# Kernel tuning notes

Hardware: AMD Instinct MI355X
Metric: run time of the kernel (lower is better)

## Reference

```python
"""Hybrid decoder block: parallel head groups (stick-breaking attention heads + multi-scale
causal pooling channel groups) sharing one combined input projection and one output
projection, followed by a dense SwiGLU FFN. Both sub-layers use sandwich RMSNorm and
adaLN shift/scale/gate conditioning from a per-sequence vector c.

Inputs:  x (BATCH, SEQ, D_MODEL), c (BATCH, D_MODEL), per-layer weights stacked on a DEPTH axis.
Output:  (BATCH, SEQ, D_MODEL)
"""
import math
import jax, jax.numpy as jnp
from jax import lax

D_MODEL = 1024
BATCH = 16
SEQ = 2048
DEPTH = 1

MIX_WIDTH = D_MODEL
SB_WIDTH = D_MODEL // 2
SB_HEADS = 8
SB_HEAD_DIM = SB_WIDTH // SB_HEADS
POOL_WIDTH = MIX_WIDTH - SB_WIDTH
POOL_WINDOWS = (2, 4, 8, 16)
POOL_GROUPS = len(POOL_WINDOWS)
POOL_GROUP_DIM = POOL_WIDTH // POOL_GROUPS
IN_WIDTH = 3 * SB_WIDTH + POOL_WIDTH
D_FF = -(-8 * D_MODEL // (3 * 256)) * 256
Q_BLOCK = 128
N_MOD = 6
EPS = 1e-6


def rmsnorm(x, g):
    xf = x.astype(jnp.float32)
    y = xf * lax.rsqrt(jnp.mean(xf * xf, axis=-1, keepdims=True) + EPS)
    return (y * g.astype(jnp.float32)).astype(x.dtype)


def stick_breaking_attention(q, k, v):
    """q, k, v: (B, H, S, dh). Strictly causal stick-breaking attention, 128-query blocks.
    logA[t,s] = logsigmoid(z_ts) + sum_{s<j<t} logsigmoid(-z_tj), z = q.k / sqrt(dh)."""
    S = q.shape[2]
    inv_sqrt = 1.0 / math.sqrt(q.shape[-1])
    outs = []
    for i in range(S // Q_BLOCK):
        L = (i + 1) * Q_BLOCK
        qb = q[:, :, i * Q_BLOCK:L].astype(jnp.float32)
        kb = k[:, :, :L].astype(jnp.float32)
        vb = v[:, :, :L].astype(jnp.float32)
        z = jnp.einsum('bhqd,bhkd->bhqk', qb, kb) * inv_sqrt
        t_idx = i * Q_BLOCK + jnp.arange(Q_BLOCK)[:, None]
        s_idx = jnp.arange(L)[None, :]
        mask = s_idx < t_idx
        log1m = jnp.where(mask, -jax.nn.softplus(z), 0.0)
        after = lax.cumsum(log1m, axis=3, reverse=True) - log1m
        logw = jax.nn.log_sigmoid(z) + after
        w = jnp.where(mask, jnp.exp(jnp.where(mask, logw, 0.0)), 0.0)
        outs.append(jnp.einsum('bhqk,bhkd->bhqd', w, vb))
    return jnp.concatenate(outs, axis=2).astype(v.dtype)


def pooling_mixer(u, w_pool, pool_scale):
    """u: (B, S, POOL_WIDTH). Group g takes the trailing mean over POOL_WINDOWS[g]
    positions (cumulative-sum form, shorter window at the start) minus the token itself,
    then a per-group linear map and a per-channel scale."""
    B, S, P = u.shape
    uf = u.astype(jnp.float32)
    cs = jnp.concatenate([jnp.zeros((B, 1, P), jnp.float32), jnp.cumsum(uf, axis=1)], axis=1)
    t = jnp.arange(S)
    parts = []
    for g, win in enumerate(POOL_WINDOWS):
        sl = slice(g * POOL_GROUP_DIM, (g + 1) * POOL_GROUP_DIM)
        lo = jnp.maximum(t + 1 - win, 0)
        cnt = (t + 1 - lo).astype(jnp.float32)
        csg = cs[..., sl]
        mean = (csg[:, 1:] - csg[:, lo]) / cnt[None, :, None]
        parts.append(mean - uf[..., sl])
    pooled = jnp.stack(parts, axis=2)
    y = jnp.einsum('bsgc,gcd->bsgd', pooled, w_pool.astype(jnp.float32)).reshape(B, S, P)
    return (y * pool_scale.astype(jnp.float32)).astype(u.dtype)


def setup_inputs(seed: int = 0) -> dict:
    key = jax.random.key(seed)
    ks = jax.random.split(key, 16)
    f32 = jnp.float32

    def nrm(k, shape, fan_in):
        return jax.random.normal(k, shape, f32) * fan_in ** -0.5

    def gain(k):
        return 1.0 + 0.05 * jax.random.normal(k, (DEPTH, D_MODEL), f32)

    return {
        "x": jax.random.normal(ks[0], (BATCH, SEQ, D_MODEL), f32),
        "c": jax.random.normal(ks[1], (BATCH, D_MODEL), f32),
        "w_cond": nrm(ks[2], (DEPTH, D_MODEL, N_MOD * D_MODEL), D_MODEL),
        "b_cond": 0.01 * jax.random.normal(ks[3], (DEPTH, N_MOD * D_MODEL), f32),
        "g_mix_pre": gain(ks[4]),
        "g_mix_post": gain(ks[5]),
        "w_in": nrm(ks[6], (DEPTH, D_MODEL, IN_WIDTH), D_MODEL),
        "w_pool": nrm(ks[7], (DEPTH, POOL_GROUPS, POOL_GROUP_DIM, POOL_GROUP_DIM), POOL_GROUP_DIM),
        "pool_scale": 1.0 + 0.1 * jax.random.normal(ks[8], (DEPTH, POOL_WIDTH), f32),
        "w_out": nrm(ks[9], (DEPTH, MIX_WIDTH, D_MODEL), MIX_WIDTH),
        "g_ffn_pre": gain(ks[10]),
        "g_ffn_post": gain(ks[11]),
        "w_gate": nrm(ks[12], (DEPTH, D_MODEL, D_FF), D_MODEL),
        "w_up": nrm(ks[13], (DEPTH, D_MODEL, D_FF), D_MODEL),
        "w_down": nrm(ks[14], (DEPTH, D_FF, D_MODEL), D_FF),
    }


def reference(x, c, w_cond, b_cond, g_mix_pre, g_mix_post, w_in, w_pool, pool_scale,
              w_out, g_ffn_pre, g_ffn_post, w_gate, w_up, w_down):
    B, S, D = x.shape
    for l in range(DEPTH):
        mod = jax.nn.silu(c) @ w_cond[l] + b_cond[l]
        shift_m, scale_m, gate_m, shift_f, scale_f, gate_f = [
            m[:, None, :] for m in jnp.split(mod, N_MOD, axis=-1)]

        h = rmsnorm(x, g_mix_pre[l]) * (1.0 + scale_m) + shift_m
        proj = h @ w_in[l]
        q, k, v, u = jnp.split(proj, [SB_WIDTH, 2 * SB_WIDTH, 3 * SB_WIDTH], axis=-1)
        to_heads = lambda a: a.reshape(B, S, SB_HEADS, SB_HEAD_DIM).transpose(0, 2, 1, 3)
        attn = stick_breaking_attention(to_heads(q), to_heads(k), to_heads(v))
        attn = attn.transpose(0, 2, 1, 3).reshape(B, S, SB_WIDTH)
        pool = pooling_mixer(u, w_pool[l], pool_scale[l])
        mix = jnp.concatenate([attn, pool], axis=-1) @ w_out[l]
        x = x + gate_m * rmsnorm(mix, g_mix_post[l])

        h = rmsnorm(x, g_ffn_pre[l]) * (1.0 + scale_f) + shift_f
        f = (jax.nn.silu(h @ w_gate[l]) * (h @ w_up[l])) @ w_down[l]
        x = x + gate_f * rmsnorm(f, g_ffn_post[l])
    return x
```

## Files before the change

kernel.hip:

```cpp
#include <hip/hip_runtime.h>
#include <hip/hip_cooperative_groups.h>
#include <cstdio>
#include <cstdint>
namespace cg = cooperative_groups;
namespace pg8 {
#define PG8_LAS __attribute__((address_space(3)))
typedef unsigned short bf16_t;
typedef short bf16x8 __attribute__((ext_vector_type(8)));
typedef float f32x4 __attribute__((ext_vector_type(4)));
typedef unsigned u32x4 __attribute__((ext_vector_type(4)));
constexpr int BM = 256, BK = 64, HALF = 128, HTB = HALF * BK * 2  , STAGE_BYTES = 8 * HTB, NXCD = 8, WGM = 8;

__host__ __device__ __forceinline__ int lds_byte(int r, int c) { const int st = (r >> 4) * 2 + (c >> 5), rr = r & 15, cc = c & 31, ob = rr * 64 + cc * 2; return st * 1024 + (ob ^ (((ob >> 9) & 1) << 5)); }
__host__ __device__ __forceinline__ void stage_rc(int b, int& R, int& C) { const int st = b / 1024, sb = b % 1024, swz = sb ^ (((sb >> 9) & 1) << 5); R = (st >> 1) * 16 + swz / 64; C = (st & 1) * 32 + (swz % 64) / 2; }
__host__ __device__ __forceinline__ int perm32(int rho) { const int n = rho >> 4, i = rho & 15; return 8 * (i >> 2) + 4 * n + (i & 3); }

struct Unit { int pm, pn; };
struct Gemm { const bf16_t* A; const bf16_t* Bt; int M, N, K; };

struct StaticOrder {
    int nM, nN, nwg, G, c;
    __host__ __device__ void init(int M, int N, int G_, int c_) { nM = M / BM; nN = N / BM; nwg = nM * nN; G = G_; c = c_; }
    __host__ __device__ bool next(int i, Unit& u) const {
        const long L = (long)i * G + c; if (L >= nwg) return false;
// ... 157 lines not shown
        for (int t = 0; t < nt; t += 2) {
            const bool last = (t == nt - 2);
            const char* a1 = cA + (size_t)(t + 1) * kstep;
            const char* a2 = last ? nA : cA + (size_t)(t + 2) * kstep; const char* b2 = last ? nB : cB + (size_t)(t + 2) * kstep;
            const char* a3 = a2 + kstep; const char* b3 = b2 + kstep;
            if (last && has_next) S.a_ready(nxt);
            if constexpr (SP2) {
            PG8_LDB(B0, 0, 0); PG8_LDB(B1, 0, 1); PG8_SCHED; PG8_LDA(At, 0, 0); PG8_STAGE(PG8_SA(1, 1), a1 + hstep, voffA);
            PG8_WAIT_V(8); PG8_WAIT_L(0); PG8_BAR; PG8_MMA(0, 0, At, B0); PG8_MMA(0, 1, At, B1); PG8_BAR; PG8_SCHED;
            PG8_LDA(At, 0, 1); PG8_STAGE(PG8_SB(0, 0), b2, voffB); PG8_STAGE(PG8_SB(0, 1), b2 + hstep, voffB); PG8_STAGE(PG8_SA(0, 0), a2, voffA);
            PG8_WAIT_V(8); PG8_WAIT_L(0); PG8_BAR; PG8_MMA(1, 0, At, B0); PG8_MMA(1, 1, At, B1); PG8_BAR; PG8_SCHED;
            PG8_LDB(B0, 1, 0); PG8_LDB(B1, 1, 1); PG8_SCHED; PG8_LDA(At, 1, 0); PG8_STAGE(PG8_SA(0, 1), a2 + hstep, voffA);
            PG8_WAIT_V(8); PG8_WAIT_L(0); PG8_BAR; PG8_MMA(0, 0, At, B0); PG8_MMA(0, 1, At, B1); PG8_BAR; PG8_SCHED;
            PG8_LDA(At, 1, 1); PG8_STAGE(PG8_SB(1, 0), b3, voffB); PG8_STAGE(PG8_SB(1, 1), b3 + hstep, voffB); PG8_STAGE(PG8_SA(1, 0), a3, voffA);
            PG8_WAIT_V(8); PG8_WAIT_L(0); PG8_BAR; PG8_MMA(1, 0, At, B0); PG8_MMA(1, 1, At, B1); PG8_BAR; PG8_SCHED;
            } else {
            PG8_LDB(B0, 0, 0); PG8_SCHED; PG8_LDA(At, 0, 0); PG8_STAGE(PG8_SA(1, 1), a1 + hstep, voffA);
            PG8_WAIT_L(8); PG8_BAR; PG8_WAIT_L(0); PG8_MMA(0, 0, At, B0); PG8_BAR; PG8_SCHED;
            PG8_LDB(B1, 0, 1); PG8_STAGE(PG8_SB(0, 0), b2, voffB);
            PG8_BAR; PG8_WAIT_L(0); PG8_MMA(0, 1, At, B1); PG8_BAR;
            PG8_LDA(At, 0, 1); PG8_STAGE(PG8_SA(0, 0), a2, voffA);
            PG8_BAR; PG8_WAIT_L(0); PG8_MMA(1, 0, At, B0); PG8_BAR; PG8_SCHED;
            PG8_STAGE(PG8_SB(0, 1), b2 + hstep, voffB);
            PG8_WAIT_V(6); PG8_BAR; PG8_MMA(1, 1, At, B1); PG8_BAR;
            PG8_LDB(B0, 1, 0); PG8_SCHED; PG8_LDA(At, 1, 0); PG8_STAGE(PG8_SA(0, 1), a2 + hstep, voffA);
            PG8_WAIT_L(8); PG8_BAR; PG8_WAIT_L(0); PG8_MMA(0, 0, At, B0); PG8_BAR; PG8_SCHED;
            PG8_LDB(B1, 1, 1); PG8_STAGE(PG8_SB(1, 0), b3, voffB);
            PG8_BAR; PG8_WAIT_L(0); PG8_MMA(0, 1, At, B1); PG8_BAR;
            PG8_LDA(At, 1, 1); PG8_STAGE(PG8_SA(1, 0), a3, voffA);
            PG8_BAR; PG8_WAIT_L(0); PG8_MMA(1, 0, At, B0); PG8_BAR; PG8_SCHED;
            PG8_STAGE(PG8_SB(1, 1), b3 + hstep, voffB);
            PG8_WAIT_V(6); PG8_BAR; PG8_MMA(1, 1, At, B1); PG8_BAR;
            }
        }
        if constexpr (ALIGN_EPI) { if (wr == 0) PG8_BAR; }
        if constexpr (!Epi::AFTER_DRAIN) { E(acc, cur, wr, wc, fr, fq); S.done(cur); }
        if (!has_next) break;
#pragma unroll
        for (int a = 0; a < 2; ++a)
#pragma unroll
            for (int b = 0; b < 2; ++b)
#pragma unroll
                for (int m = 0; m < 4; ++m)
#pragma unroll
                    for (int n = 0; n < 2; ++n) acc[a][b][m][n] = (f32x4){0.f, 0.f, 0.f, 0.f};
        cur = nxt; cA = nA; cB = nB; ++ui;
        if constexpr (ALIGN_EPI) { if (wr == 1) PG8_BAR; }
    }
    PG8_WAIT_V(0);
    if constexpr (!ALIGN_EPI) { if (wr == 0) PG8_BAR; }
    PG8_BAR;
    if constexpr (Epi::AFTER_DRAIN) { E.fused(acc, cur, wr, wc, fr, fq, lds, wid, lane); S.done(cur); }
#undef PG8_SA
#undef PG8_SB
#undef PG8_STAGE
#undef PG8_LDA
#undef PG8_LDB
#undef PG8_MMA
#undef PG8_WAIT_V
#undef PG8_WAIT_L
#undef PG8_BAR
#undef PG8_SCHED
}
}

#ifndef PG8_SP2
#define PG8_SP2 true
#endif
#ifndef PG8_ALIGN
#define PG8_ALIGN true
#endif

constexpr int BATCH = 16, SEQ = 2048, D = 1024, M = BATCH * SEQ;
constexpr int NH = 8, HD = 64, SBW = 512, PW = 512, DFF = 2816, NMOD = 6;
constexpr int PROJ_LD = 1536;
constexpr float EPS = 1e-6f;
constexpr float C2 = 0.125f * 1.4426950408889634f;
constexpr int NWAVES = 8;
#ifndef DUP
#define DUP 0
#endif
constexpr size_t MiB = 1u << 20;
constexpr size_t WS_MOD = 0;
constexpr size_t WS_CTL = 512 * 1024, CTL_BYTES = 16384;
constexpr size_t WS_WIN = 1 * MiB;
constexpr size_t WS_WO = 5 * MiB;
constexpr size_t WS_WGU = 7 * MiB;
constexpr size_t WS_WD = 18 * MiB;
constexpr size_t WS_H = 24 * MiB;
constexpr size_t WS_MIX = 88 * MiB;
constexpr size_t WS_PROJ = 152 * MiB;
constexpr size_t WS_VT = 248 * MiB;
constexpr size_t WS_CAT = 280 * MiB;
constexpr size_t WS_ACT = 152 * MiB;
constexpr size_t WS_X1 = 344 * MiB;
constexpr size_t WS_XB = 408 * MiB;
constexpr size_t WS_PART = 409 * MiB;
constexpr size_t WS_END = 416 * MiB;
static_assert(WS_ACT + (size_t)M * DFF * 2 <= WS_END, "ws map");
constexpr int LDS_BYTES = 147456;

#define GAS __attribute__((address_space(1)))
#define LAS __attribute__((address_space(3)))
typedef unsigned short bf16;
typedef unsigned v4u __attribute__((ext_vector_type(4)));
typedef unsigned v2u __attribute__((ext_vector_type(2)));
typedef float f32x4 __attribute__((ext_vector_type(4)));
typedef float f32x16 __attribute__((ext_vector_type(16)));
typedef short bf16x8 __attribute__((ext_vector_type(8)));
typedef float f32x2_t __attribute__((ext_vector_type(2))); typedef __bf16 bf16x2_t __attribute__((ext_vector_type(2)));
__device__ __forceinline__ unsigned pk2(float lo, float hi) { f32x2_t v = {lo, hi}; bf16x2_t b = __builtin_convertvector(v, bf16x2_t); return __builtin_bit_cast(unsigned, b); }
__device__ __forceinline__ float bf_lo(unsigned w) { return __uint_as_float(w << 16); }
__device__ __forceinline__ float bf_hi(unsigned w) { return __uint_as_float(w & 0xffff0000u); }
__device__ __forceinline__ float wave_sum(float v) {
#pragma unroll
    for (int o = 1; o < 64; o <<= 1) v += __shfl_xor(v, o);
    return v;
}

struct Params {
    const float *x, *c, *w_cond, *b_cond, *g_mix_pre, *g_mix_post, *w_in, *w_pool, *pool_scale, *w_out, *g_ffn_pre, *g_ffn_post, *w_gate, *w_up, *w_down;
    float* out; unsigned char* ws; int use_cg_sync; int pad;
};

__device__ __forceinline__ void transpose_item(const float* W, int ldw, bf16* WT, int ldt, int k0, int n0, int drow0, LAS float* scr, int lane) {
#pragma unroll
    for (int i = 0; i < 32; ++i) { const int kk = 2 * i + (lane >> 5); scr[kk * 33 + (lane & 31)] = __builtin_nontemporal_load(W + (size_t)(k0 + kk) * ldw + n0 + (lane & 31)); }
    asm volatile("s_waitcnt lgkmcnt(0)" ::: "memory");
    const int c = lane & 7;
#pragma unroll
    for (int j = 0; j < 4; ++j) { const int n = (lane >> 3) + 8 * j; const LAS float* s = scr + (8 * c) * 33 + n;
        v4u o; o.x = pk2(s[0 * 33], s[1 * 33]); o.y = pk2(s[2 * 33], s[3 * 33]); o.z = pk2(s[4 * 33], s[5 * 33]); o.w = pk2(s[6 * 33], s[7 * 33]);
        *(v4u*)(WT + (size_t)(drow0 + n) * ldt + k0 + 8 * c) = o; }
    asm volatile("s_waitcnt lgkmcnt(0)" ::: "memory");
}

__device__ __forceinline__ void p0_prologue(const Params& P, LAS unsigned char* lds, int tid, int lane, int wave, int mode = 3) {
    LAS float* sc = (LAS float*)lds;
    LAS float* red = (LAS float*)(lds + 4096);
    float* part = (float*)(P.ws + WS_PART);
    if (mode & 1) for (int item = blockIdx.x; item < 256; item += gridDim.x) {
        const int kc = item >> 4, cc = item & 15;
        for (int i = tid; i < 1024; i += NWAVES * 64) { const int b = i >> 6, kk = i & 63; const float v = P.c[b * D + 64 * kc + kk]; sc[kk * 16 + b] = v / (1.0f + __expf(-v)); }
        __syncthreads();
        if (tid < 480) {
            const int cg4 = tid % 96, ks = tid / 96;
            f32x4 acc[16];
#pragma unroll
            for (int b = 0; b < 16; ++b) acc[b] = (f32x4){0.f, 0.f, 0.f, 0.f};
            const float* wp = P.w_cond + (size_t)(64 * kc + ks) * (NMOD * D) + 384 * cc + 4 * cg4;
            f32x4 wv[13];
#pragma unroll
            for (int i = 0; i < 13; ++i) wv[i] = (ks + 5 * i < 64) ? __builtin_nontemporal_load((const f32x4*)(wp + (size_t)(5 * i) * (NMOD * D))) : (f32x4){0.f, 0.f, 0.f, 0.f};
#pragma unroll
            for (int i = 0; i < 13; ++i) { const int kk = (ks + 5 * i < 64) ? ks + 5 * i : 63; const LAS f32x4* s4 = (const LAS f32x4*)(sc + kk * 16);
#pragma unroll
                for (int q = 0; q < 4; ++q) { const f32x4 s = s4[q]; acc[4 * q + 0] += wv[i] * s[0]; acc[4 * q + 1] += wv[i] * s[1]; acc[4 * q + 2] += wv[i] * s[2]; acc[4 * q + 3] += wv[i] * s[3]; } }
#pragma unroll
            for (int b = 0; b < 16; ++b) *(LAS f32x4*)(red + (ks * 16 + b) * 384 + 4 * cg4) = acc[b];
        }
        __syncthreads();
        for (int idx = tid; idx < 16 * 384; idx += NWAVES * 64) { const int b = idx / 384, col = idx % 384; float s = 0.f;
#pragma unroll
            for (int ks = 0; ks < 5; ++ks) s += red[(ks * 16 + b) * 384 + col];
            part[((size_t)kc * 16 + b) * (NMOD * D) + 384 * cc + col] = s; }
        __syncthreads();
    }
    LAS float* scr = (LAS float*)(lds + wave * 16384);
    const int gw = blockIdx.x * NWAVES + wave, NGW = gridDim.x * NWAVES;
    bf16* WinT = (bf16*)(P.ws + WS_WIN); bf16* WoT = (bf16*)(P.ws + WS_WO); bf16* WguT = (bf16*)(P.ws + WS_WGU); bf16* WdT = (bf16*)(P.ws + WS_WD);
    constexpr int I_IN = 16 * 64, I_O = 8 * 32, I_G = 16 * 88, I_D = 44 * 32, I_E = 16 * 64;
    constexpr int NITEMS = I_IN + I_O + 2 * I_G + I_D + I_E;
    if (mode & 2) for (int it = gw; it < NITEMS; it += NGW) {
        int r = it;
        if (r < I_IN) { const int kb = r >> 6, nb = r & 63, n0 = nb * 32; const int sec = n0 >> 9;
            const int drow = (sec == 2) ? 1536 + (n0 - 1024) : (sec == 3) ? 1024 + (n0 - 1536) : n0;
            transpose_item(P.w_in, 2048, WinT, 1024, kb * 64, n0, drow, scr, lane); continue; } r -= I_IN;
        if (r < I_O) { const int kb = r >> 5, nb = r & 31; transpose_item(P.w_out, 1024, WoT, 1024, kb * 64, nb * 32, nb * 32, scr, lane); continue; } r -= I_O;
        if (r < I_G) { const int kb = r / 88, nb = r % 88, n0 = nb * 32; transpose_item(P.w_gate, DFF, WguT, 1024, kb * 64, n0, (n0 >> 7) * 256 + (n0 & 127), scr, lane); continue; } r -= I_G;
        if (r < I_G) { const int kb = r / 88, nb = r % 88, n0 = nb * 32; transpose_item(P.w_up, DFF, WguT, 1024, kb * 64, n0, (n0 >> 7) * 256 + 128 + (n0 & 127), scr, lane); continue; } r -= I_G;
        if (r < I_D) { const int kb = r >> 5, nb = r & 31; transpose_item(P.w_down, 1024, WdT, DFF, kb * 64, nb * 32, nb * 32, scr, lane); continue; } r -= I_D;
        {
            const int nb = r & 15, kc = r >> 4, g = kc >> 4, kl0 = (kc & 15) * 8, n = nb * 64 + lane;
            float acc[8];
#pragma unroll
            for (int i = 0; i < 8; ++i) acc[i] = 0.f;
            const float* wpp = P.w_pool + (size_t)g * 128 * 128 + (size_t)kl0 * 128;
            const float* wop = P.w_out + (size_t)(512 + g * 128) * 1024 + n;
            const float* psp = P.pool_scale + g * 128;
#pragma unroll 16
            for (int c = 0; c < 128; ++c) { const float wo = wop[(size_t)c * 1024] * psp[c];
#pragma unroll
                for (int i = 0; i < 8; ++i) acc[i] += wpp[i * 128 + c] * wo; }
            v4u o; o.x = pk2(acc[0], acc[1]); o.y = pk2(acc[2], acc[3]); o.z = pk2(acc[4], acc[5]); o.w = pk2(acc[6], acc[7]);
            *(v4u*)(WoT + (size_t)n * 1024 + 512 + g * 128 + kl0) = o;
        }
    }
}

__device__ __forceinline__ f32x4 unpack_bf4(v2u w) { return (f32x4){bf_lo(w.x), bf_hi(w.x), bf_lo(w.y), bf_hi(w.y)}; }
__device__ __forceinline__ float sumsq4(const f32x4 (&v)[4]) { float ss = 0.f;
#pragma unroll
    for (int j = 0; j < 4; ++j) ss += (v[j][0] * v[j][0] + v[j][1] * v[j][1]) + (v[j][2] * v[j][2] + v[j][3] * v[j][3]);
    return ss; }
constexpr int NPF = 3;
__device__ __forceinline__ void p1_rows(const Params& P, LAS unsigned char* lds, int tid, int lane, int wave) {
    const int gw = blockIdx.x * NWAVES + wave, NGW = gridDim.x * NWAVES;
    float* mod = (float*)(P.ws + WS_MOD); bf16* H = (bf16*)(P.ws + WS_H); const float* part = (const float*)(P.ws + WS_PART);
    LAS float* ms = (LAS float*)lds;
    for (int ch = gw; ch < M / 16; ch += NGW) {
        const int r0 = ch * 16, b = r0 / SEQ;
        {
            const int sub = ((ch - wave) / NWAVES) & 15;
            float sv[5]; int cols[5];
#pragma unroll
            for (int j = 0; j < 5; ++j) { cols[j] = j < 4 ? tid + 512 * j : 2048 + 256 * sub + (tid & 255); sv[j] = P.b_cond[cols[j]]; }
#pragma unroll 4
            for (int kc = 0; kc < 16; ++kc) { const float* pp = part + ((size_t)kc * 16 + b) * (NMOD * D);
#pragma unroll
                for (int j = 0; j < 5; ++j) sv[j] += pp[cols[j]]; }
            __syncthreads();
#pragma unroll
            for (int j = 0; j < 4; ++j) ms[cols[j]] = sv[j];
            if (tid < 256) mod[(size_t)b * (NMOD * D) + cols[4]] = sv[4];
            __syncthreads();
        }
        const f32x4* xb = (const f32x4*)(P.x + (size_t)r0 * D) + lane;
        f32x4 ring[NPF + 1][4];
#pragma unroll
        for (int r = 0; r < NPF; ++r)
#pragma unroll
            for (int j = 0; j < 4; ++j) ring[r][j] = __builtin_nontemporal_load(xb + (size_t)r * (D / 4) + 64 * j);
        f32x4 a[4], sh[4];
#pragma unroll
        for (int j = 0; j < 4; ++j) { const int c0 = 4 * lane + 256 * j; const f32x4 g = *(const f32x4*)(P.g_mix_pre + c0), scl = *(const LAS f32x4*)(ms + D + c0); a[j] = g * (scl + 1.0f); sh[j] = *(const LAS f32x4*)(ms + c0); }
#pragma unroll 1
        for (int rb = 0; rb < 16; rb += NPF + 1)
#pragma unroll
        for (int rk = 0; rk < NPF + 1; ++rk) { const int r = rb + rk;
            if (r + NPF < 16) {
#pragma unroll
                for (int j = 0; j < 4; ++j) ring[(rk + NPF) % (NPF + 1)][j] = __builtin_nontemporal_load(xb + (size_t)(r + NPF) * (D / 4) + 64 * j); }
            const f32x4 (&v)[4] = ring[rk];
            const float rstd = 1.0f / sqrtf(wave_sum(sumsq4(v)) * (1.0f / D) + EPS);
            v2u* o8 = (v2u*)(H + (size_t)(r0 + r) * D) + lane;
#pragma unroll
            for (int j = 0; j < 4; ++j) { const f32x4 y = v[j] * rstd * a[j] + sh[j]; v2u w; w.x = pk2(y[0], y[1]); w.y = pk2(y[2], y[3]); o8[64 * j] = w; }
        }
    }
}
__device__ __forceinline__ void p5_rows(const Params& P, int lane, int wave) {
    const int gw = blockIdx.x * NWAVES + wave, NGW = gridDim.x * NWAVES;
    const float* mod = (const float*)(P.ws + WS_MOD); bf16* H = (bf16*)(P.ws + WS_H); const bf16* MIX = (const bf16*)(P.ws + WS_MIX);
    for (int ch = gw; ch < M / 16; ch += NGW) {
        const int r0 = ch * 16, b = r0 / SEQ; const float* mb = mod + (size_t)b * (NMOD * D);
        const f32x4* xb = (const f32x4*)(P.x + (size_t)r0 * D) + lane; const v2u* mbp = (const v2u*)(MIX + (size_t)r0 * D) + lane;
        f32x4 rx[NPF + 1][4]; v2u rm[NPF + 1][4];
#pragma unroll
        for (int r = 0; r < NPF; ++r)
#pragma unroll
            for (int j = 0; j < 4; ++j) { rm[r][j] = __builtin_nontemporal_load(mbp + (size_t)r * (D / 4) + 64 * j); rx[r][j] = __builtin_nontemporal_load(xb + (size_t)r * (D / 4) + 64 * j); }
        f32x4 gm[4], a[4], sh[4];
#pragma unroll
        for (int j = 0; j < 4; ++j) { const int c0 = 4 * lane + 256 * j;
            gm[j] = *(const f32x4*)(mb + 2 * D + c0) * *(const f32x4*)(P.g_mix_post + c0);
            a[j] = *(const f32x4*)(P.g_ffn_pre + c0) * (*(const f32x4*)(mb + 4 * D + c0) + 1.0f); sh[j] = *(const f32x4*)(mb + 3 * D + c0); }
#pragma unroll 1
        for (int rb = 0; rb < 16; rb += NPF + 1)
#pragma unroll
        for (int rk = 0; rk < NPF + 1; ++rk) { const int r = rb + rk;
            if (r + NPF < 16) {
#pragma unroll
                for (int j = 0; j < 4; ++j) { rm[(rk + NPF) % (NPF + 1)][j] = __builtin_nontemporal_load(mbp + (size_t)(r + NPF) * (D / 4) + 64 * j); rx[(rk + NPF) % (NPF + 1)][j] = __builtin_nontemporal_load(xb + (size_t)(r + NPF) * (D / 4) + 64 * j); } }
            const size_t row = (size_t)(r0 + r);
            f32x4 mv[4], xv[4];
#pragma unroll
            for (int j = 0; j < 4; ++j) { mv[j] = unpack_bf4(rm[rk][j]); xv[j] = rx[rk][j]; }
            const float rstd = 1.0f / sqrtf(wave_sum(sumsq4(mv)) * (1.0f / D) + EPS);
#pragma unroll
            for (int j = 0; j < 4; ++j) xv[j] = xv[j] + gm[j] * (mv[j] * rstd);
            const float rstd2 = 1.0f / sqrtf(wave_sum(sumsq4(xv)) * (1.0f / D) + EPS);
            v2u* x8 = (v2u*)((bf16*)(P.ws + WS_X1) + row * D) + lane; v2u* o8 = (v2u*)(H + row * D) + lane;
#pragma unroll
            for (int j = 0; j < 4; ++j) { v2u xw; xw.x = pk2(xv[j][0], xv[j][1]); xw.y = pk2(xv[j][2], xv[j][3]); __builtin_nontemporal_store(xw, x8 + 64 * j);
                const f32x4 y = xv[j] * rstd2 * a[j] + sh[j]; v2u w; w.x = pk2(y[0], y[1]); w.y = pk2(y[2], y[3]); o8[64 * j] = w; }
        }
    }
}
__device__ __forceinline__ void p8_rows(const Params& P, int lane, int wave) {
    const int gw = blockIdx.x * NWAVES + wave, NGW = gridDim.x * NWAVES;
    const float* mod = (const float*)(P.ws + WS_MOD); const bf16* FB = (const bf16*)(P.ws + WS_MIX); const bf16* X1 = (const bf16*)(P.ws + WS_X1);
    for (int ch = gw; ch < M / 16; ch += NGW) {
        const int r0 = ch * 16, b = r0 / SEQ; const float* mb = mod + (size_t)b * (NMOD * D);
        f32x4* ob = (f32x4*)(P.out + (size_t)r0 * D) + lane; const v2u* fbp = (const v2u*)(FB + (size_t)r0 * D) + lane; const v2u* xbp = (const v2u*)(X1 + (size_t)r0 * D) + lane;
        v2u rx[NPF + 1][4], rf[NPF + 1][4];
#pragma unroll
        for (int r = 0; r < NPF; ++r)
#pragma unroll
            for (int j = 0; j < 4; ++j) { rf[r][j] = __builtin_nontemporal_load(fbp + (size_t)r * (D / 4) + 64 * j); rx[r][j] = __builtin_nontemporal_load(xbp + (size_t)r * (D / 4) + 64 * j); }
        f32x4 gf[4];
#pragma unroll
        for (int j = 0; j < 4; ++j) { const int c0 = 4 * lane + 256 * j; gf[j] = *(const f32x4*)(mb + 5 * D + c0) * *(const f32x4*)(P.g_ffn_post + c0); }
#pragma unroll 1
        for (int rb = 0; rb < 16; rb += NPF + 1)
#pragma unroll
        for (int rk = 0; rk < NPF + 1; ++rk) { const int r = rb + rk;
            if (r + NPF < 16) {
#pragma unroll
                for (int j = 0; j < 4; ++j) { rf[(rk + NPF) % (NPF + 1)][j] = __builtin_nontemporal_load(fbp + (size_t)(r + NPF) * (D / 4) + 64 * j); rx[(rk + NPF) % (NPF + 1)][j] = __builtin_nontemporal_load(xbp + (size_t)(r + NPF) * (D / 4) + 64 * j); } }
            f32x4 fv[4];
#pragma unroll
            for (int j = 0; j < 4; ++j) fv[j] = unpack_bf4(rf[rk][j]);
            const float rstd = 1.0f / sqrtf(wave_sum(sumsq4(fv)) * (1.0f / D) + EPS);
#pragma unroll
            for (int j = 0; j < 4; ++j) __builtin_nontemporal_store(unpack_bf4(rx[rk][j]) + gf[j] * (fv[j] * rstd), ob + (size_t)r * (D / 4) + 64 * j);
        }
    }
}

template <int VAR> __device__ __forceinline__ void attn_unit(const bf16* PROJ, const bf16* VT, bf16* CAT, int b, int h, int qb, int lane) {
    const int r32 = lane & 31, hi = lane >> 5, t0 = qb * 32;
    const bf16* Qp = PROJ + ((size_t)(b * NH + h) * 64 + qb) * 2048 + lane * 8;
    bf16x8 qf[4];
#pragma unroll
    for (int d0 = 0; d0 < 4; ++d0) qf[d0] = *(const bf16x8*)(Qp + d0 * 512);
    const bf16* Kp = PROJ + (size_t)M * SBW + (size_t)(b * NH + h) * (SEQ * HD) + lane * 8;
    const bf16* Vp = VT + (size_t)(b * NH + h) * (SEQ * HD) + lane * 8;
    f32x16 o0 = {}, o1 = {};
    float qc = 1.0f;
    bf16x8 ka[4], va[4], kb[4], vb[4], kc[4], vc[4];
#define LOADK(KF, jt) do { const int jt_ = (jt) > 0 ? (jt) : 0; const bf16* kp_ = Kp + jt_ * 2048; \
        _Pragma("unroll") for (int d0 = 0; d0 < 4; ++d0) KF[d0] = *(const bf16x8*)(kp_ + d0 * 512); } while (0)
#define LOADV(VF, jt) do { const int jt_ = (jt) > 0 ? (jt) : 0; const bf16* vp_ = Vp + jt_ * 2048; \
        VF[0] = *(const bf16x8*)(vp_); VF[1] = *(const bf16x8*)(vp_ + 512); VF[2] = *(const bf16x8*)(vp_ + 1024); VF[3] = *(const bf16x8*)(vp_ + 1536); } while (0)
#define TILE(KF, VF, jt, DIAG) do { \
        f32x16 s = {}; \
        _Pragma("unroll") for (int d0 = 0; d0 < 4; ++d0) s = __builtin_amdgcn_mfma_f32_32x32x16_bf16(KF[d0], qf[d0], s, 0, 0, 0); \
        LOADK(KF, (jt) - 3); \
        float e[16], dd[16]; \
        _Pragma("unroll") for (int r = 0; r < 16; ++r) { e[r] = __builtin_amdgcn_exp2f(__builtin_fminf(s[r], 120.0f)); dd[r] = 1.0f + e[r]; }     \
        if (DIAG) {                                                            \
            _Pragma("unroll") for (int r = 0; r < 16; ++r) { const int kk = 8 * hi + (r & 7) + 16 * (r >> 3); if (kk >= r32) { e[r] = 0.0f; dd[r] = 1.0f; } } } \
        const float G0 = ((dd[0] * dd[1]) * (dd[2] * dd[3])) * ((dd[4] * dd[5]) * (dd[6] * dd[7])); \
        const float G1 = ((dd[8] * dd[9]) * (dd[10] * dd[11])) * ((dd[12] * dd[13]) * (dd[14] * dd[15])); \
        const auto x0 = __builtin_amdgcn_permlane32_swap(__float_as_uint(G0), __float_as_uint(G0), false, false);     \
        const auto x1 = __builtin_amdgcn_permlane32_swap(__float_as_uint(G1), __float_as_uint(G1), false, false); \
        const float T0 = __uint_as_float(x0[0]) * __uint_as_float(x0[1]), T1 = __uint_as_float(x1[0]) * __uint_as_float(x1[1]); \
          \
        float r1 = __builtin_amdgcn_rcpf(qc * (hi ? 1.0f : __uint_as_float(x1[1])) * G1); \
        float r0 = __builtin_amdgcn_rcpf(qc * T1 * (hi ? 1.0f : __uint_as_float(x0[1])) * G0); \
        float w[16]; \
        _Pragma("unroll") for (int r = 0; r < 8; ++r) { w[r] = e[r] * r0; r0 *= dd[r]; w[8 + r] = e[8 + r] * r1; r1 *= dd[8 + r]; } \
        qc *= T0 * T1; \
        v4u pa0, pa1; \
        pa0.x = pk2(w[0], w[1]); pa0.y = pk2(w[2], w[3]); pa0.z = pk2(w[4], w[5]); pa0.w = pk2(w[6], w[7]); \
        pa1.x = pk2(w[8], w[9]); pa1.y = pk2(w[10], w[11]); pa1.z = pk2(w[12], w[13]); pa1.w = pk2(w[14], w[15]); \
        const bf16x8 P0 = __builtin_bit_cast(bf16x8, pa0), P1 = __builtin_bit_cast(bf16x8, pa1); \
        o0 = __builtin_amdgcn_mfma_f32_32x32x16_bf16(VF[0], P0, o0, 0, 0, 0); \
        o1 = __builtin_amdgcn_mfma_f32_32x32x16_bf16(VF[2], P0, o1, 0, 0, 0); \
        o0 = __builtin_amdgcn_mfma_f32_32x32x16_bf16(VF[1], P1, o0, 0, 0, 0); \
        o1 = __builtin_amdgcn_mfma_f32_32x32x16_bf16(VF[3], P1, o1, 0, 0, 0); \
        LOADV(VF, (jt) - 3); \
    } while (0)
#define DONE(jt) ((jt) == 0 || __ballot(qc <= 8.507059e37f) == 0ull)
    LOADK(ka, qb); LOADV(va, qb); LOADK(kb, qb - 1); LOADV(vb, qb - 1); LOADK(kc, qb - 2); LOADV(vc, qb - 2);
    TILE(ka, va, qb, true);
    if (!DONE(qb)) {
        int j = qb - 1;
        for (;;) {
            TILE(kb, vb, j, false); if (DONE(j)) break; --j;
            TILE(kc, vc, j, false); if (DONE(j)) break; --j;
            TILE(ka, va, j, false); if (DONE(j)) break; --j;
        }
    }
#undef LOADK
#undef LOADV
#undef TILE
#undef DONE
    bf16* Op = CAT + (size_t)(b * SEQ + t0 + r32) * D + h * HD + 4 * hi;
#pragma unroll
    for (int g = 0; g < 4; ++g) {
        v2u w0, w1; w0.x = pk2(o0[4 * g], o0[4 * g + 1]); w0.y = pk2(o0[4 * g + 2], o0[4 * g + 3]); w1.x = pk2(o1[4 * g], o1[4 * g + 1]); w1.y = pk2(o1[4 * g + 2], o1[4 * g + 3]);
        *(v2u*)(Op + 8 * g) = w0; *(v2u*)(Op + 32 + 8 * g) = w1; }
}
__device__ __forceinline__ void p3_mixers(const Params& P, LAS unsigned char* lds, int tid, int lane, int wave, int mode = 3) {
    const bf16* PROJ = (const bf16*)(P.ws + WS_PROJ); const bf16* VT = (const bf16*)(P.ws + WS_VT); bf16* CAT = (bf16*)(P.ws + WS_CAT);
    const int gw = blockIdx.x * NWAVES + wave, NGW = gridDim.x * NWAVES;
    constexpr int NQB = SEQ / 32, NUNITS = BATCH * NH * NQB;
    if (mode & 1) {
        LAS unsigned* qctr = (LAS unsigned*)(lds + 131072 + 1024) + ((mode >> 4) & 1);
        bf16* dst = (mode & 16) ? (bf16*)(P.ws + WS_END) : CAT;
        const unsigned per_wg = (unsigned)(NUNITS / (int)gridDim.x);
        for (;;) {
            unsigned i = 0; if (lane == 0) i = __hip_atomic_fetch_add(qctr, 1u, __ATOMIC_RELAXED, __HIP_MEMORY_SCOPE_WORKGROUP);
            i = (unsigned)__builtin_amdgcn_readfirstlane((int)i);
            if (i >= per_wg) break;
            const int u = (int)(i >> 3) * NGW + (int)blockIdx.x * NWAVES + (int)(i & 7), qb = u % NQB, bh = u / NQB;
            attn_unit<0>(PROJ, VT, dst, bh / NH, bh % NH, qb, lane);
        }
    }
    if (mode & 2) for (int wi = gw; wi < M / 16; wi += NGW) {
        const int m0 = wi * 16, sq0 = m0 & (SEQ - 1), g = lane >> 4, win = 2 << g;
        const bf16* up = PROJ + (size_t)2 * M * SBW + (size_t)m0 * PW + lane * 8;
        float acc[8];
#pragma unroll
        for (int i = 0; i < 8; ++i) acc[i] = 0.f;
#pragma unroll
        for (int i = 1; i < 16; ++i) { const bool valid = (i < win) && (sq0 - i >= 0); const v4u w = *(const v4u*)(up - (ptrdiff_t)(valid ? i : 0) * PW); const float f = valid ? 1.0f : 0.0f;
            acc[0] += f * bf_lo(w.x); acc[1] += f * bf_hi(w.x); acc[2] += f * bf_lo(w.y); acc[3] += f * bf_hi(w.y); acc[4] += f * bf_lo(w.z); acc[5] += f * bf_hi(w.z); acc[6] += f * bf_lo(w.w); acc[7] += f * bf_hi(w.w); }
#pragma unroll 4
        for (int r = 0; r < 16; ++r) {
            const int sq = sq0 + r, ob = sq - (win - 1); const bool valid = ob >= 0;
            const v4u cur = *(const v4u*)(up + (size_t)r * PW);
            const v4u old = *(const v4u*)(up + (ptrdiff_t)(valid ? r - (win - 1) : r) * PW); const float f = valid ? 1.0f : 0.0f;
            const float c0 = bf_lo(cur.x), c1 = bf_hi(cur.x), c2 = bf_lo(cur.y), c3 = bf_hi(cur.y), c4 = bf_lo(cur.z), c5 = bf_hi(cur.z), c6 = bf_lo(cur.w), c7 = bf_hi(cur.w);
            acc[0] += c0; acc[1] += c1; acc[2] += c2; acc[3] += c3; acc[4] += c4; acc[5] += c5; acc[6] += c6; acc[7] += c7;
            const float inv = 1.0f / (float)((sq + 1 < win) ? sq + 1 : win);
            v4u o; o.x = pk2(acc[0] * inv - c0, acc[1] * inv - c1); o.y = pk2(acc[2] * inv - c2, acc[3] * inv - c3); o.z = pk2(acc[4] * inv - c4, acc[5] * inv - c5); o.w = pk2(acc[6] * inv - c6, acc[7] * inv - c7);
            *(v4u*)(CAT + (size_t)(m0 + r) * D + SBW + lane * 8) = o;
            acc[0] -= f * bf_lo(old.x); acc[1] -= f * bf_hi(old.x); acc[2] -= f * bf_lo(old.y); acc[3] -= f * bf_hi(old.y); acc[4] -= f * bf_lo(old.z); acc[5] -= f * bf_hi(old.z); acc[6] -= f * bf_lo(old.w); acc[7] -= f * bf_hi(old.w);
        }
    }
}

typedef GAS unsigned gu32;
#define XB_TMO      128
#define XB_XCNT(j)  (256  + 64 * (j))
#define XB_XSUB(j)  (1280 + 64 * (j))
#define XB_XGEN(j)  (2304 + 64 * (j))
#define XB_TOP      3328
#define XB_TOPGEN   3392
#define XCD_BAR_WORDS 3456
#define XB_SPIN_CAP (1u << 18)

__device__ __forceinline__ unsigned xb_ld(unsigned* p)              { return __hip_atomic_load(p, __ATOMIC_RELAXED, __HIP_MEMORY_SCOPE_AGENT); }
__device__ __forceinline__ unsigned xb_add(unsigned* p, unsigned v) { return __hip_atomic_fetch_add(p, v, __ATOMIC_RELAXED, __HIP_MEMORY_SCOPE_AGENT); }
__device__ __forceinline__ unsigned xb_xcc_id() { return (unsigned)__builtin_amdgcn_s_getreg((3 << 11) | 20) & 0xFu; }
#define XB_SPIN(cond, bar) do { unsigned _sp = 0; while (cond) { __builtin_amdgcn_s_sleep(1); \
    if ((++_sp & 255u) == 0u) { if (xb_ld(&(bar)[XB_TMO])) break; if (_sp > XB_SPIN_CAP) { atomicAdd(&(bar)[XB_TMO], 1u); break; } } } } while (0)

struct XcdBarrier {
    unsigned* bar; unsigned x;
    volatile LAS unsigned* st;
};

__device__ __forceinline__ XcdBarrier xcd_barrier_post(unsigned* bar, volatile LAS unsigned* st) {
    XcdBarrier b; b.bar = bar; b.x = xb_xcc_id(); b.st = st;
    if (threadIdx.x == 0) (void)xb_add(&bar[XB_XCNT(b.x)], 1u);
    return b;
}
__device__ __forceinline__ void xcd_barrier_complete(unsigned* bar, unsigned x, unsigned& nloc, unsigned& nx) {
    const unsigned G = gridDim.x * gridDim.y * gridDim.z;
    unsigned sum, cnt, mine, sp = 0u;
    for (;;) {
        sum = 0u; cnt = 0u; mine = 0u;
#pragma unroll
        for (unsigned j = 0; j < 16; ++j) { const unsigned c = xb_ld(&bar[XB_XCNT(j)]); sum += c; cnt += (c > 0u) ? 1u : 0u; mine = (j == x) ? c : mine; }
        if (sum == G) break;
        __builtin_amdgcn_s_sleep(1);
        if ((++sp & 255u) == 0u) { if (xb_ld(&bar[XB_TMO])) break; if (sp > XB_SPIN_CAP) { atomicAdd(&bar[XB_TMO], 1u); break; } }
    }
    nloc = mine > 0u ? mine : 1u; nx = cnt > 0u ? cnt : 1u;
}

__device__ __forceinline__ void xcd_barrier(const XcdBarrier& b) {
    asm volatile("s_waitcnt vmcnt(0)" ::: "memory");
    __syncthreads();
    if (threadIdx.x == 0) {
        unsigned* bar = b.bar;
        __builtin_amdgcn_s_waitcnt(0);
        unsigned nloc = b.st[0], nx = b.st[1];
        if (nloc == 0u) { xcd_barrier_complete(bar, b.x, nloc, nx); b.st[0] = nloc; b.st[1] = nx; }
        const unsigned old = xb_add(&bar[XB_XSUB(b.x)], 1u);
        const unsigned gen = old / nloc;
        if (old + 1u == (gen + 1u) * nloc) {
            __builtin_amdgcn_fence(__ATOMIC_RELEASE, "agent");
            asm volatile("s_waitcnt vmcnt(0)" ::: "memory");
            const unsigned og = xb_add(&bar[XB_TOP], 1u);
            const unsigned tg = og / nx;
            if (og + 1u == (tg + 1u) * nx) xb_add(&bar[XB_TOPGEN], 1u);
            else XB_SPIN(xb_ld(&bar[XB_TOPGEN]) == tg, bar);
            __builtin_amdgcn_fence(__ATOMIC_ACQUIRE, "agent");
            xb_add(&bar[XB_XGEN(b.x)], 1u);
            asm volatile("s_waitcnt vmcnt(0)" ::: "memory");
        } else {
            XB_SPIN(xb_ld(&bar[XB_XGEN(b.x)]) == gen, bar);
            __builtin_amdgcn_fence(__ATOMIC_ACQUIRE, "agent");
            asm volatile("s_waitcnt vmcnt(0)" ::: "memory");
        }
    }
    __syncthreads();
}

__global__ void __launch_bounds__(NWAVES * 64, 2) hybrid_fwd(Params P) {
    extern __shared__ __attribute__((aligned(16))) unsigned char lds_raw[];
    cg::grid_group grid = cg::this_grid();
    LAS unsigned char* lds = (LAS unsigned char*)lds_raw;
    const int tid = threadIdx.x, lane = tid & 63, wave = __builtin_amdgcn_readfirstlane(tid >> 6);
    const int G = gridDim.x, bx = blockIdx.x;
    bf16* WinT = (bf16*)(P.ws + WS_WIN); bf16* WoT = (bf16*)(P.ws + WS_WO); bf16* WguT = (bf16*)(P.ws + WS_WGU); bf16* WdT = (bf16*)(P.ws + WS_WD);
    bf16* H = (bf16*)(P.ws + WS_H); bf16* MIX = (bf16*)(P.ws + WS_MIX); bf16* PROJ = (bf16*)(P.ws + WS_PROJ); bf16* VT = (bf16*)(P.ws + WS_VT); bf16* CAT = (bf16*)(P.ws + WS_CAT); bf16* ACT = (bf16*)(P.ws + WS_ACT);

    volatile LAS unsigned* bst = (volatile LAS unsigned*)(lds + 131072 + 512);
    if (tid < 2) bst[tid] = 0u;
    if (tid >= 64 && tid < 68) ((volatile LAS unsigned*)(lds + 131072 + 1024))[tid - 64] = 0u;
    __syncthreads();
    const XcdBarrier bar = xcd_barrier_post((unsigned*)(P.ws + WS_CTL), bst);
    if (P.use_cg_sync) grid.sync();
#define GRID_BAR() xcd_barrier(bar)
    p0_prologue(P, lds, tid, lane, wave);
    if (DUP == 1) { __syncthreads(); p0_prologue(P, lds, tid, lane, wave); }
    if (DUP == 11) { __syncthreads(); p0_prologue(P, lds, tid, lane, wave, 1); }
    if (DUP == 12) { __syncthreads(); p0_prologue(P, lds, tid, lane, wave, 2); }
    GRID_BAR();
    p1_rows(P, lds, tid, lane, wave);
    if (DUP == 2) p1_rows(P, lds, tid, lane, wave);
    GRID_BAR();
    {
        { pg8::Gemm g{H, WinT, M, PROJ_LD, D}; pg8::StaticOrder S; S.init(M, PROJ_LD, G, bx);
          pg8::EpiQKU E{PROJ, PROJ + (size_t)M * SBW, PROJ + (size_t)2 * M * SBW, C2};
          pg8::gemm_phase<pg8::EpiQKU, pg8::StaticOrder, PG8_ALIGN, PG8_SP2>(lds, g, S, E); }
        { pg8::Gemm g{WinT + (size_t)PROJ_LD * D, H, SBW, M, D}; pg8::StaticOrder S; S.init(SBW, M, G, bx);
          pg8::EpiVT E{VT};
          pg8::gemm_phase<pg8::EpiVT, pg8::StaticOrder, PG8_ALIGN, PG8_SP2>(lds, g, S, E); }
        if (DUP == 20) { pg8::Gemm g{H, WinT, M, PROJ_LD, D}; pg8::StaticOrder S; S.init(M, PROJ_LD, G, bx);
          pg8::EpiQKU E{PROJ, PROJ + (size_t)M * SBW, PROJ + (size_t)2 * M * SBW, C2};
          pg8::gemm_phase<pg8::EpiQKU, pg8::StaticOrder, PG8_ALIGN, PG8_SP2>(lds, g, S, E); }
        if (DUP == 21) { pg8::Gemm g{WinT + (size_t)PROJ_LD * D, H, SBW, M, D}; pg8::StaticOrder S; S.init(SBW, M, G, bx);
          pg8::EpiVT E{VT};
          pg8::gemm_phase<pg8::EpiVT, pg8::StaticOrder, PG8_ALIGN, PG8_SP2>(lds, g, S, E); }
    }
    GRID_BAR();
    p3_mixers(P, lds, tid, lane, wave);
    if (DUP == 3) p3_mixers(P, lds, tid, lane, wave, 3 + 4);
    if (DUP == 31) p3_mixers(P, lds, tid, lane, wave, 1 + 4);
    if (DUP == 33) p3_mixers(P, lds, tid, lane, wave, 1 + 8);
    if (DUP == 34) p3_mixers(P, lds, tid, lane, wave, 1 + 16);
    if (DUP == 32) p3_mixers(P, lds, tid, lane, wave, 2);
    GRID_BAR();
    {
        pg8::Gemm g{CAT, WoT, M, D, D}; pg8::StaticOrder S; S.init(M, D, G, bx);
        pg8::EpiBf16<0> E{MIX, D, nullptr, 0, 0, 1.f};
        pg8::gemm_phase<pg8::EpiBf16<0>, pg8::StaticOrder, PG8_ALIGN, PG8_SP2>(lds, g, S, E);
        if (DUP == 4) pg8::gemm_phase<pg8::EpiBf16<0>, pg8::StaticOrder, PG8_ALIGN, PG8_SP2>(lds, g, S, E);
    }
    GRID_BAR();
    p5_rows(P, lane, wave);
    if (DUP == 5) p5_rows(P, lane, wave);
    GRID_BAR();
    {
        pg8::Gemm g{H, WguT, M, 2 * DFF, D}; pg8::StaticOrder S; S.init(M, 2 * DFF, G, bx);
        pg8::EpiSwiGLU E{ACT, DFF};
        pg8::gemm_phase<pg8::EpiSwiGLU, pg8::StaticOrder, PG8_ALIGN, PG8_SP2>(lds, g, S, E);
        if (DUP == 6) pg8::gemm_phase<pg8::EpiSwiGLU, pg8::StaticOrder, PG8_ALIGN, PG8_SP2>(lds, g, S, E);
    }
    GRID_BAR();
    {
        pg8::Gemm g{ACT, WdT, M, D, DFF}; pg8::StaticOrder S; S.init(M, D, G, bx);
        pg8::EpiBf16<0> E{MIX, D, nullptr, 0, 0, 1.f};
        pg8::gemm_phase<pg8::EpiBf16<0>, pg8::StaticOrder, PG8_ALIGN, PG8_SP2>(lds, g, S, E);
        if (DUP == 7) pg8::gemm_phase<pg8::EpiBf16<0>, pg8::StaticOrder, PG8_ALIGN, PG8_SP2>(lds, g, S, E);
    }
    GRID_BAR();
    if (DUP == 9) { for (int i = 0; i < 16; ++i) GRID_BAR(); }
    p8_rows(P, lane, wave);
}

extern "C" void kernel_launch(void* const* d_in, const int* in_sizes, int n_in, void* d_out, int out_size, void* d_ws, size_t ws_size, hipStream_t stream) {
    static int grid = 0;
    if (grid == 0) {
        if (n_in != 15 || in_sizes[0] != M * D || out_size != M * D || ws_size < WS_END) { fprintf(stderr, "kernel_launch: unexpected shapes (n_in %d, in0 %d, out %d, ws %zu); nothing launched\n", n_in, n_in > 0 ? in_sizes[0] : -1, out_size, ws_size); grid = -1; return; }
        int dev = 0, cus = 0, per_cu = 0;
        if (hipGetDevice(&dev) != hipSuccess || hipDeviceGetAttribute(&cus, hipDeviceAttributeMultiprocessorCount, dev) != hipSuccess) { grid = -1; return; }
        if (hipFuncSetAttribute((const void*)hybrid_fwd, hipFuncAttributeMaxDynamicSharedMemorySize, LDS_BYTES) != hipSuccess) { fprintf(stderr, "kernel_launch: hipFuncSetAttribute failed\n"); grid = -1; return; }
        if (hipOccupancyMaxActiveBlocksPerMultiprocessor(&per_cu, (const void*)hybrid_fwd, NWAVES * 64, LDS_BYTES) != hipSuccess || per_cu < 1) { fprintf(stderr, "kernel_launch: occupancy query says %d blocks per CU\n", per_cu); per_cu = 1; }
        (void)hipGetLastError();
        grid = cus * per_cu;
    }
    if (grid < 0) return;
    if (hipMemsetAsync((char*)d_ws + WS_CTL, 0, CTL_BYTES, stream) != hipSuccess) { fprintf(stderr, "kernel_launch: memset of the barrier words failed\n"); return; }
    Params p{};
    p.x = (const float*)d_in[0]; p.c = (const float*)d_in[1]; p.w_cond = (const float*)d_in[2]; p.b_cond = (const float*)d_in[3]; p.g_mix_pre = (const float*)d_in[4]; p.g_mix_post = (const float*)d_in[5];
    p.w_in = (const float*)d_in[6]; p.w_pool = (const float*)d_in[7]; p.pool_scale = (const float*)d_in[8]; p.w_out = (const float*)d_in[9]; p.g_ffn_pre = (const float*)d_in[10]; p.g_ffn_post = (const float*)d_in[11];
    p.w_gate = (const float*)d_in[12]; p.w_up = (const float*)d_in[13]; p.w_down = (const float*)d_in[14];
    p.out = (float*)d_out; p.ws = (unsigned char*)d_ws;
    void* args[] = {&p};
    const hipError_t e = hipLaunchCooperativeKernel((const void*)hybrid_fwd, dim3(grid), dim3(NWAVES * 64), args, LDS_BYTES, stream);
    if (e != hipSuccess) fprintf(stderr, "kernel_launch: cooperative launch failed: %s (grid %d)\n", hipGetErrorString(e), grid);
}
```

Baseline: 912.8 us.

## Remap blocks to XCD-local virtual ids and use per-XCD barriers when safe

Gives each block a virtual id based on its XCD and its arrival rank within that XCD. When the layout checks out (8 XCDs with 32 blocks each), it also swaps the grid-wide barrier for a per-XCD barrier. Attention work units are remapped so each XCD owns whole batch/head slices, and GEMM tile ordering uses a virtual column id. The aim is to keep data and synchronisation local to each XCD (L2 reuse, cheaper barriers), but only barriering within an XCD risks cross-XCD data dependencies between phases. Row phases and GEMM outputs read data produced by other XCDs, so correctness depends on the partitioning lining up.

```diff
diff --git a/kernel.hip b/kernel.hip
--- a/kernel.hip
+++ b/kernel.hip
@@ -263,7 +263,7 @@
 #endif
 constexpr size_t MiB = 1u << 20;
 constexpr size_t WS_MOD = 0;
-constexpr size_t WS_CTL = 512 * 1024, CTL_BYTES = 16384;
+constexpr size_t WS_CTL = 512 * 1024, CTL_BYTES = 32768;
 constexpr size_t WS_WIN = 1 * MiB;
 constexpr size_t WS_WO = 5 * MiB;
 constexpr size_t WS_WGU = 7 * MiB;
@@ -385,8 +385,8 @@
     for (int j = 0; j < 4; ++j) ss += (v[j][0] * v[j][0] + v[j][1] * v[j][1]) + (v[j][2] * v[j][2] + v[j][3] * v[j][3]);
     return ss; }
 constexpr int NPF = 3;
-__device__ __forceinline__ void p1_rows(const Params& P, LAS unsigned char* lds, int tid, int lane, int wave) {
-    const int gw = blockIdx.x * NWAVES + wave, NGW = gridDim.x * NWAVES;
+__device__ __forceinline__ void p1_rows(const Params& P, LAS unsigned char* lds, int tid, int lane, int wave, int vb) {
+    const int gw = vb * NWAVES + wave, NGW = gridDim.x * NWAVES;
     float* mod = (float*)(P.ws + WS_MOD); bf16* H = (bf16*)(P.ws + WS_H); const float* part = (const float*)(P.ws + WS_PART);
     LAS float* ms = (LAS float*)lds;
     for (int ch = gw; ch < M / 16; ch += NGW) {
@@ -430,8 +430,8 @@
         }
     }
 }
-__device__ __forceinline__ void p5_rows(const Params& P, int lane, int wave) {
-    const int gw = blockIdx.x * NWAVES + wave, NGW = gridDim.x * NWAVES;
+__device__ __forceinline__ void p5_rows(const Params& P, int lane, int wave, int vb) {
+    const int gw = vb * NWAVES + wave, NGW = gridDim.x * NWAVES;
     const float* mod = (const float*)(P.ws + WS_MOD); bf16* H = (bf16*)(P.ws + WS_H); const bf16* MIX = (const bf16*)(P.ws + WS_MIX);
     for (int ch = gw; ch < M / 16; ch += NGW) {
         const int r0 = ch * 16, b = r0 / SEQ; const float* mb = mod + (size_t)b * (NMOD * D);
@@ -468,8 +468,8 @@
         }
     }
 }
-__device__ __forceinline__ void p8_rows(const Params& P, int lane, int wave) {
-    const int gw = blockIdx.x * NWAVES + wave, NGW = gridDim.x * NWAVES;
+__device__ __forceinline__ void p8_rows(const Params& P, int lane, int wave, int vb) {
+    const int gw = vb * NWAVES + wave, NGW = gridDim.x * NWAVES;
     const float* mod = (const float*)(P.ws + WS_MOD); const bf16* FB = (const bf16*)(P.ws + WS_MIX); const bf16* X1 = (const bf16*)(P.ws + WS_X1);
     for (int ch = gw; ch < M / 16; ch += NGW) {
         const int r0 = ch * 16, b = r0 / SEQ; const float* mb = mod + (size_t)b * (NMOD * D);
@@ -564,9 +564,9 @@
         v2u w0, w1; w0.x = pk2(o0[4 * g], o0[4 * g + 1]); w0.y = pk2(o0[4 * g + 2], o0[4 * g + 3]); w1.x = pk2(o1[4 * g], o1[4 * g + 1]); w1.y = pk2(o1[4 * g + 2], o1[4 * g + 3]);
         *(v2u*)(Op + 8 * g) = w0; *(v2u*)(Op + 32 + 8 * g) = w1; }
 }
-__device__ __forceinline__ void p3_mixers(const Params& P, LAS unsigned char* lds, int tid, int lane, int wave, int mode = 3) {
+__device__ __forceinline__ void p3_mixers(const Params& P, LAS unsigned char* lds, int tid, int lane, int wave, int vb, int mode = 3) {
     const bf16* PROJ = (const bf16*)(P.ws + WS_PROJ); const bf16* VT = (const bf16*)(P.ws + WS_VT); bf16* CAT = (bf16*)(P.ws + WS_CAT);
-    const int gw = blockIdx.x * NWAVES + wave, NGW = gridDim.x * NWAVES;
+    const int gw = vb * NWAVES + wave, NGW = gridDim.x * NWAVES;
     constexpr int NQB = SEQ / 32, NUNITS = BATCH * NH * NQB;
     if (mode & 1) {
         LAS unsigned* qctr = (LAS unsigned*)(lds + 131072 + 1024) + ((mode >> 4) & 1);
@@ -576,8 +576,8 @@
             unsigned i = 0; if (lane == 0) i = __hip_atomic_fetch_add(qctr, 1u, __ATOMIC_RELAXED, __HIP_MEMORY_SCOPE_WORKGROUP);
             i = (unsigned)__builtin_amdgcn_readfirstlane((int)i);
             if (i >= per_wg) break;
-            const int u = (int)(i >> 3) * NGW + (int)blockIdx.x * NWAVES + (int)(i & 7), qb = u % NQB, bh = u / NQB;
-            attn_unit<0>(PROJ, VT, dst, bh / NH, bh % NH, qb, lane);
+            const int lu = (int)(i >> 3) * 256 + (vb & 31) * NWAVES + (int)(i & 7), qb = lu & (NQB - 1), bhl = lu >> 6;
+            attn_unit<0>(PROJ, VT, dst, 2 * (vb >> 5) + (bhl >> 3), bhl & 7, qb, lane);
         }
     }
     if (mode & 2) for (int wi = gw; wi < M / 16; wi += NGW) {
@@ -673,6 +673,20 @@
     __syncthreads();
 }
 
+__device__ __forceinline__ void xcd_local_barrier(unsigned* ctl, unsigned x) {
+    asm volatile("s_waitcnt vmcnt(0)" ::: "memory");
+    __syncthreads();
+    if (threadIdx.x == 0) {
+        __builtin_amdgcn_s_waitcnt(0);
+        const unsigned old = xb_add(&ctl[5120 + 64 * x], 1u), gen = old / 32u;
+        if (old + 1u == (gen + 1u) * 32u) xb_add(&ctl[6144 + 64 * x], 1u);
+        else XB_SPIN(xb_ld(&ctl[6144 + 64 * x]) == gen, ctl);
+        __builtin_amdgcn_fence(__ATOMIC_ACQUIRE, "agent");
+        asm volatile("s_waitcnt vmcnt(0)" ::: "memory");
+    }
+    __syncthreads();
+}
+
 __global__ void __launch_bounds__(NWAVES * 64, 2) hybrid_fwd(Params P) {
     extern __shared__ __attribute__((aligned(16))) unsigned char lds_raw[];
     cg::grid_group grid = cg::this_grid();
@@ -688,63 +702,75 @@
     __syncthreads();
     const XcdBarrier bar = xcd_barrier_post((unsigned*)(P.ws + WS_CTL), bst);
     if (P.use_cg_sync) grid.sync();
+    unsigned* ctl = (unsigned*)(P.ws + WS_CTL);
+    volatile LAS unsigned* vinfo = (volatile LAS unsigned*)(lds + 131072 + 1536);
+    if (tid == 0) vinfo[0] = xb_add(&ctl[4096 + 64 * bar.x], 1u);
 #define GRID_BAR() xcd_barrier(bar)
     p0_prologue(P, lds, tid, lane, wave);
     if (DUP == 1) { __syncthreads(); p0_prologue(P, lds, tid, lane, wave); }
     if (DUP == 11) { __syncthreads(); p0_prologue(P, lds, tid, lane, wave, 1); }
     if (DUP == 12) { __syncthreads(); p0_prologue(P, lds, tid, lane, wave, 2); }
     GRID_BAR();
-    p1_rows(P, lds, tid, lane, wave);
-    if (DUP == 2) p1_rows(P, lds, tid, lane, wave);
+    if (tid == 0) { bool ok = bar.x < 8u;
+        for (unsigned j = 0; j < 16; ++j) ok = ok && (xb_ld(&ctl[XB_XCNT(j)]) == (j < 8u ? 32u : 0u));
+        vinfo[1] = ok ? 1u : 0u; }
+    __syncthreads();
+    const bool xloc = vinfo[1] != 0u;
+    const int vb = xloc ? (int)(bar.x * 32u + vinfo[0]) : bx;
+    const int vc = xloc ? (int)(vinfo[0] * 8u + bar.x) : bx;
+#undef GRID_BAR
+#define GRID_BAR() do { if (xloc) xcd_local_barrier(ctl, bar.x); else xcd_barrier(bar); } while (0)
+    p1_rows(P, lds, tid, lane, wave, vb);
+    if (DUP == 2) p1_rows(P, lds, tid, lane, wave, vb);
     GRID_BAR();
     {
-        { pg8::Gemm g{H, WinT, M, PROJ_LD, D}; pg8::StaticOrder S; S.init(M, PROJ_LD, G, bx);
+        { pg8::Gemm g{H, WinT, M, PROJ_LD, D}; pg8::StaticOrder S; S.init(M, PROJ_LD, G, vc);
           pg8::EpiQKU E{PROJ, PROJ + (size_t)M * SBW, PROJ + (size_t)2 * M * SBW, C2};
           pg8::gemm_phase<pg8::EpiQKU, pg8::StaticOrder, PG8_ALIGN, PG8_SP2>(lds, g, S, E); }
-        { pg8::Gemm g{WinT + (size_t)PROJ_LD * D, H, SBW, M, D}; pg8::StaticOrder S; S.init(SBW, M, G, bx);
+        { pg8::Gemm g{WinT + (size_t)PROJ_LD * D, H, SBW, M, D}; pg8::StaticOrder S; S.init(SBW, M, G, vc);
           pg8::EpiVT E{VT};
           pg8::gemm_phase<pg8::EpiVT, pg8::StaticOrder, PG8_ALIGN, PG8_SP2>(lds, g, S, E); }
-        if (DUP == 20) { pg8::Gemm g{H, WinT, M, PROJ_LD, D}; pg8::StaticOrder S; S.init(M, PROJ_LD, G, bx);
+        if (DUP == 20) { pg8::Gemm g{H, WinT, M, PROJ_LD, D}; pg8::StaticOrder S; S.init(M, PROJ_LD, G, vc);
           pg8::EpiQKU E{PROJ, PROJ + (size_t)M * SBW, PROJ + (size_t)2 * M * SBW, C2};
           pg8::gemm_phase<pg8::EpiQKU, pg8::StaticOrder, PG8_ALIGN, PG8_SP2>(lds, g, S, E); }
-        if (DUP == 21) { pg8::Gemm g{WinT + (size_t)PROJ_LD * D, H, SBW, M, D}; pg8::StaticOrder S; S.init(SBW, M, G, bx);
+        if (DUP == 21) { pg8::Gemm g{WinT + (size_t)PROJ_LD * D, H, SBW, M, D}; pg8::StaticOrder S; S.init(SBW, M, G, vc);
           pg8::EpiVT E{VT};
           pg8::gemm_phase<pg8::EpiVT, pg8::StaticOrder, PG8_ALIGN, PG8_SP2>(lds, g, S, E); }
     }
     GRID_BAR();
-    p3_mixers(P, lds, tid, lane, wave);
-    if (DUP == 3) p3_mixers(P, lds, tid, lane, wave, 3 + 4);
-    if (DUP == 31) p3_mixers(P, lds, tid, lane, wave, 1 + 4);
-    if (DUP == 33) p3_mixers(P, lds, tid, lane, wave, 1 + 8);
-    if (DUP == 34) p3_mixers(P, lds, tid, lane, wave, 1 + 16);
-    if (DUP == 32) p3_mixers(P, lds, tid, lane, wave, 2);
+    p3_mixers(P, lds, tid, lane, wave, vb);
+    if (DUP == 3) p3_mixers(P, lds, tid, lane, wave, vb, 3 + 4);
+    if (DUP == 31) p3_mixers(P, lds, tid, lane, wave, vb, 1 + 4);
+    if (DUP == 33) p3_mixers(P, lds, tid, lane, wave, vb, 1 + 8);
+    if (DUP == 34) p3_mixers(P, lds, tid, lane, wave, vb, 1 + 16);
+    if (DUP == 32) p3_mixers(P, lds, tid, lane, wave, vb, 2);
     GRID_BAR();
     {
-        pg8::Gemm g{CAT, WoT, M, D, D}; pg8::StaticOrder S; S.init(M, D, G, bx);
+        pg8::Gemm g{CAT, WoT, M, D, D}; pg8::StaticOrder S; S.init(M, D, G, vc);
         pg8::EpiBf16<0> E{MIX, D, nullptr, 0, 0, 1.f};
         pg8::gemm_phase<pg8::EpiBf16<0>, pg8::StaticOrder, PG8_ALIGN, PG8_SP2>(lds, g, S, E);
         if (DUP == 4) pg8::gemm_phase<pg8::EpiBf16<0>, pg8::StaticOrder, PG8_ALIGN, PG8_SP2>(lds, g, S, E);
     }
     GRID_BAR();
-    p5_rows(P, lane, wave);
-    if (DUP == 5) p5_rows(P, lane, wave);
+    p5_rows(P, lane, wave, vb);
+    if (DUP == 5) p5_rows(P, lane, wave, vb);
     GRID_BAR();
     {
-        pg8::Gemm g{H, WguT, M, 2 * DFF, D}; pg8::StaticOrder S; S.init(M, 2 * DFF, G, bx);
+        pg8::Gemm g{H, WguT, M, 2 * DFF, D}; pg8::StaticOrder S; S.init(M, 2 * DFF, G, vc);
         pg8::EpiSwiGLU E{ACT, DFF};
         pg8::gemm_phase<pg8::EpiSwiGLU, pg8::StaticOrder, PG8_ALIGN, PG8_SP2>(lds, g, S, E);
         if (DUP == 6) pg8::gemm_phase<pg8::EpiSwiGLU, pg8::StaticOrder, PG8_ALIGN, PG8_SP2>(lds, g, S, E);
     }
     GRID_BAR();
     {
-        pg8::Gemm g{ACT, WdT, M, D, DFF}; pg8::StaticOrder S; S.init(M, D, G, bx);
+        pg8::Gemm g{ACT, WdT, M, D, DFF}; pg8::StaticOrder S; S.init(M, D, G, vc);
         pg8::EpiBf16<0> E{MIX, D, nullptr, 0, 0, 1.f};
         pg8::gemm_phase<pg8::EpiBf16<0>, pg8::StaticOrder, PG8_ALIGN, PG8_SP2>(lds, g, S, E);
         if (DUP == 7) pg8::gemm_phase<pg8::EpiBf16<0>, pg8::StaticOrder, PG8_ALIGN, PG8_SP2>(lds, g, S, E);
     }
     GRID_BAR();
     if (DUP == 9) { for (int i = 0; i < 16; ++i) GRID_BAR(); }
-    p8_rows(P, lane, wave);
+    p8_rows(P, lane, wave, vb);
 }
 
 extern "C" void kernel_launch(void* const* d_in, const int* in_sizes, int n_in, void* d_out, int out_size, void* d_ws, size_t ws_size, hipStream_t stream) {
```

Measured after the change: 854.4 us. -6.4%, faster.
